# Performance work log

Measured on AMD Instinct MI355X. Metric: run time of the kernel, lower is better.

## Reference

```python
"""Hybrid streaming-encoder residual block (1 layer), parallel head groups.

Inputs:  x (BATCH, SEQ, D_MODEL) float32 plus per-layer parameters (leading DEPTH axis).
Output:  (BATCH, SEQ, D_MODEL) float32.

Layer l:
  h   = RMSNorm_pre(x)
  [B | C | u | v] = h @ W_in            (one combined input projection)
  conv group : y_a = B * conv3_causal(C * u)       8 heads x 128 ch
  pool group : y_b = per-group Linear(mean_{trailing w}(v) - v), w in {2,4,8,16}
  per-head RMSNorm of each group, per-channel scale on pool group
  x = x + RMSNorm_post( concat(y_a, y_b) @ W_out )
  x = x + RMSNorm_post2( SwiGLU( RMSNorm_pre2(x) ) )
All mixing is causal in time (hence chunk-causal for CHUNK = 64).
"""
import jax, jax.numpy as jnp
from jax import lax

D_MODEL = 2048
BATCH = 2
SEQ = 8192
DEPTH = 1

D_MIX = D_MODEL
CONV_WIDTH = D_MIX // 2
CONV_HEADS = 8
CONV_HEAD_DIM = CONV_WIDTH // CONV_HEADS
CONV_K = 3
POOL_WIDTH = D_MIX - CONV_WIDTH
POOL_WINDOWS = (2, 4, 8, 16)
N_POOL_GROUPS = len(POOL_WINDOWS)
POOL_GROUP_DIM = POOL_WIDTH // N_POOL_GROUPS
IN_PROJ_WIDTH = 3 * CONV_WIDTH + POOL_WIDTH
D_FF = ((8 * D_MODEL // 3 + 255) // 256) * 256
EPS = 1e-6


def rms_norm(x, g):
    xf = x.astype(jnp.float32)
    y = xf * lax.rsqrt(jnp.mean(xf * xf, axis=-1, keepdims=True) + EPS)
    return (y * g.astype(jnp.float32)).astype(x.dtype)


def rms_norm_plain(x):
    xf = x.astype(jnp.float32)
    y = xf * lax.rsqrt(jnp.mean(xf * xf, axis=-1, keepdims=True) + EPS)
    return y.astype(x.dtype)


def short_conv_causal(u, w):
    """Depthwise causal conv over positions. u (B,S,C), w (CONV_K, C)."""
    c = u.shape[-1]
    rhs = w[:, None, :].astype(u.dtype)
    return lax.conv_general_dilated(
        u, rhs, window_strides=(1,), padding=[(CONV_K - 1, 0)],
        dimension_numbers=("NWC", "WIO", "NWC"), feature_group_count=c)


def multiscale_pool_causal(v):
    """Trailing-window mean minus the token itself, one window per channel group.
    v (B,S,POOL_WIDTH) -> (B,S,N_POOL_GROUPS,POOL_GROUP_DIM) float32."""
    bn, s, _ = v.shape
    vg = v.reshape(bn, s, N_POOL_GROUPS, POOL_GROUP_DIM).astype(jnp.float32)
    cs = jnp.cumsum(vg, axis=1)
    pos = jnp.arange(1, s + 1, dtype=jnp.float32)
    outs = []
    for gi, w in enumerate(POOL_WINDOWS):
        c = cs[:, :, gi]
        prev = jnp.pad(c, ((0, 0), (w, 0), (0, 0)))[:, :s]
        cnt = jnp.minimum(pos, float(w))[None, :, None]
        outs.append((c - prev) / cnt - vg[:, :, gi])
    return jnp.stack(outs, axis=2)


def setup_inputs(seed: int = 0) -> dict:
    key = jax.random.key(seed)
    ks = jax.random.split(key, 16)
    L = DEPTH

    def nrm(k, shape, fan_in):
        return jax.random.normal(k, shape, jnp.float32) * (fan_in ** -0.5)

    def gain(k, shape):
        return 1.0 + 0.05 * jax.random.normal(k, shape, jnp.float32)

    return {
        "x": jax.random.normal(ks[0], (BATCH, SEQ, D_MODEL), jnp.float32),
        "ln_mix_pre": gain(ks[1], (L, D_MODEL)),
        "w_in": nrm(ks[2], (L, D_MODEL, IN_PROJ_WIDTH), D_MODEL),
        "conv_w": nrm(ks[3], (L, CONV_K, CONV_WIDTH), CONV_K),
        "pool_w": nrm(ks[4], (L, N_POOL_GROUPS, POOL_GROUP_DIM, POOL_GROUP_DIM), POOL_GROUP_DIM),
        "pool_scale": gain(ks[5], (L, POOL_WIDTH)),
        "w_out": nrm(ks[6], (L, D_MIX, D_MODEL), D_MIX),
        "ln_mix_post": gain(ks[7], (L, D_MODEL)),
        "ln_ffn_pre": gain(ks[8], (L, D_MODEL)),
        "w_gate": nrm(ks[9], (L, D_MODEL, D_FF), D_MODEL),
        "w_up": nrm(ks[10], (L, D_MODEL, D_FF), D_MODEL),
        "w_down": nrm(ks[11], (L, D_FF, D_MODEL), D_FF),
        "ln_ffn_post": gain(ks[12], (L, D_MODEL)),
    }


def reference(x, ln_mix_pre, w_in, conv_w, pool_w, pool_scale, w_out, ln_mix_post,
              ln_ffn_pre, w_gate, w_up, w_down, ln_ffn_post):
    bn, s, _ = x.shape
    for l in range(DEPTH):
        h = rms_norm(x, ln_mix_pre[l])
        proj = jnp.einsum("bsd,de->bse", h, w_in[l])
        gate_b, gate_c, u, v = jnp.split(
            proj, [CONV_WIDTH, 2 * CONV_WIDTH, 3 * CONV_WIDTH], axis=-1)

        y_conv = gate_b * short_conv_causal(gate_c * u, conv_w[l])
        y_conv = rms_norm_plain(y_conv.reshape(bn, s, CONV_HEADS, CONV_HEAD_DIM))
        y_conv = y_conv.reshape(bn, s, CONV_WIDTH)

        pooled = multiscale_pool_causal(v).astype(v.dtype)
        y_pool = jnp.einsum("bsgc,gcd->bsgd", pooled, pool_w[l])
        y_pool = rms_norm_plain(y_pool).reshape(bn, s, POOL_WIDTH) * pool_scale[l]

        mixed = jnp.concatenate([y_conv, y_pool], axis=-1)
        mix_out = jnp.einsum("bse,ed->bsd", mixed, w_out[l])
        x = x + rms_norm(mix_out, ln_mix_post[l])

        hf = rms_norm(x, ln_ffn_pre[l])
        g = jnp.einsum("bsd,df->bsf", hf, w_gate[l])
        up = jnp.einsum("bsd,df->bsf", hf, w_up[l])
        ff = jnp.einsum("bsf,fd->bsd", jax.nn.silu(g) * up, w_down[l])
        x = x + rms_norm(ff, ln_ffn_post[l])
    return x
```

## Files before the change

### kernel.hip

```cpp
#include <hip/hip_runtime.h>
#include <cstdio>
#include <cstdint>
namespace pg8 {
#define PG8_LAS __attribute__((address_space(3)))
typedef unsigned short bf16_t;
typedef short bf16x8 __attribute__((ext_vector_type(8)));
typedef float f32x4 __attribute__((ext_vector_type(4)));
typedef unsigned u32x4 __attribute__((ext_vector_type(4)));
constexpr int BM = 256, BK = 64, HALF = 128, HTB = HALF * BK * 2  , STAGE_BYTES = 8 * HTB, NXCD = 8, WGM = 8;

__host__ __device__ __forceinline__ int lds_byte(int r, int c) { const int st = (r >> 4) * 2 + (c >> 5), rr = r & 15, cc = c & 31, ob = rr * 64 + cc * 2; return st * 1024 + (ob ^ (((ob >> 9) & 1) << 5)); }
__host__ __device__ __forceinline__ void stage_rc(int b, int& R, int& C) { const int st = b / 1024, sb = b % 1024, swz = sb ^ (((sb >> 9) & 1) << 5); R = (st >> 1) * 16 + swz / 64; C = (st & 1) * 32 + (swz % 64) / 2; }
__host__ __device__ __forceinline__ int perm32(int rho) { const int n = rho >> 4, i = rho & 15; return 8 * (i >> 2) + 4 * n + (i & 3); }

struct Unit { int pm, pn; };
struct Gemm { const bf16_t* A; const bf16_t* Bt; int M, N, K; int bdiv; };
__device__ __forceinline__ int btile(const Gemm& g, const Unit& u) { return u.pn + (g.bdiv ? (u.pm / g.bdiv) * (g.N / BM) : 0); }

struct StaticOrder {
    int nM, nN, nwg, G, c;
    __host__ __device__ void init(int M, int N, int G_, int c_) { nM = M / BM; nN = N / BM; nwg = nM * nN; G = G_; c = c_; }
    __host__ __device__ bool next(int i, Unit& u) const {
        const long L = (long)i * G + c; if (L >= nwg) return false;
        int wgid = (int)L; { const int q = nwg / NXCD, r = nwg % NXCD, xcd = wgid % NXCD, off = wgid / NXCD; wgid = (xcd < r ? xcd * (q + 1) : r * (q + 1) + (xcd - r) * q) + off; }
        const int nig = WGM * nN, gid = wgid / nig, fm = gid * WGM, gsz = (nM - fm) < WGM ? (nM - fm) : WGM;
        u.pm = fm + ((wgid % nig) % gsz); u.pn = (wgid % nig) / gsz; return true;
    }
    __device__ __forceinline__ void a_ready(const Unit&) const {}
    __device__ __forceinline__ void done(const Unit&) const {}
};

__device__ __forceinline__ unsigned cvt_pk_bf16(float lo, float hi) { unsigned r; asm volatile("v_cvt_pk_bf16_f32 %0, %1, %2" : "=v"(r) : "v"(lo), "v"(hi)); return r; }

struct EpiBf16 {
    static constexpr bool PERM = true, AFTER_DRAIN = false;
    bf16_t* O; int ldc;
    __device__ __forceinline__ void operator()(const f32x4 (&acc)[2][2][4][2], const Unit& u, int wr, int wc, int fr, int fq) const {
        const int row0 = u.pm * BM + wr * 64 + fr; const int col0 = u.pn * BM + wc * 32 + 8 * fq;
#pragma unroll
        for (int ai = 0; ai < 2; ++ai)
#pragma unroll
            for (int m = 0; m < 4; ++m) { bf16_t* rowp = O + (size_t)(row0 + ai * HALF + m * 16) * ldc + col0;
#pragma unroll
                for (int bj = 0; bj < 2; ++bj) { const f32x4 v0 = acc[ai][bj][m][0], v1 = acc[ai][bj][m][1];
                    u32x4 w; w.x = cvt_pk_bf16(v0[0], v0[1]); w.y = cvt_pk_bf16(v0[2], v0[3]); w.z = cvt_pk_bf16(v1[0], v1[1]); w.w = cvt_pk_bf16(v1[2], v1[3]);
                    *(u32x4*)(rowp + bj * HALF) = w; } }
    }
// ... 16 lines not shown
    }
};

struct EpiBf16Stat {
    static constexpr bool PERM = true, AFTER_DRAIN = false;
    bf16_t* O; int ldc; float* part;
    __device__ __forceinline__ void operator()(const f32x4 (&acc)[2][2][4][2], const Unit& u, int wr, int wc, int fr, int fq) const {
        const int col0 = u.pn * BM + wc * 32 + 8 * fq;
#pragma unroll
        for (int ai = 0; ai < 2; ++ai)
#pragma unroll
            for (int m = 0; m < 4; ++m) { const int r = u.pm * BM + ai * HALF + wr * 64 + m * 16 + fr; bf16_t* rowp = O + (size_t)r * ldc + col0; float s = 0.f;
#pragma unroll
                for (int bj = 0; bj < 2; ++bj) { const f32x4 v0 = acc[ai][bj][m][0], v1 = acc[ai][bj][m][1];
                    s += ((v0[0] * v0[0] + v0[1] * v0[1]) + (v0[2] * v0[2] + v0[3] * v0[3])) + ((v1[0] * v1[0] + v1[1] * v1[1]) + (v1[2] * v1[2] + v1[3] * v1[3]));
                    u32x4 w; w.x = cvt_pk_bf16(v0[0], v0[1]); w.y = cvt_pk_bf16(v0[2], v0[3]); w.z = cvt_pk_bf16(v1[0], v1[1]); w.w = cvt_pk_bf16(v1[2], v1[3]);
                    *(u32x4*)(rowp + bj * HALF) = w; }
                s += __shfl_xor(s, 16); s += __shfl_xor(s, 32);
                if (fq == 0) part[(size_t)r * 32 + u.pn * 4 + wc] = s; }
    }
};

struct EpiPool {
    static constexpr bool PERM = true, AFTER_DRAIN = false;
    bf16_t* O; int ldc; const float* scale; PG8_LAS float* scr; float eps;
    __device__ __forceinline__ void operator()(const f32x4 (&acc)[2][2][4][2], const Unit& u, int wr, int wc, int fr, int fq) const {
        const int grp = u.pm >> 6, rb = u.pm & 63;
#pragma unroll
        for (int ai = 0; ai < 2; ++ai)
#pragma unroll
            for (int m = 0; m < 4; ++m) { float s = 0.f;
#pragma unroll
                for (int bj = 0; bj < 2; ++bj)
#pragma unroll
                    for (int n = 0; n < 2; ++n) { const f32x4 v = acc[ai][bj][m][n]; s += (v[0] * v[0] + v[1] * v[1]) + (v[2] * v[2] + v[3] * v[3]); }
                s += __shfl_xor(s, 16); s += __shfl_xor(s, 32);
                if (fq == 0) scr[(ai * HALF + wr * 64 + m * 16 + fr) * 4 + wc] = s;
                asm volatile("" ::: "memory"); }
        asm volatile("s_waitcnt lgkmcnt(0)" ::: "memory"); __builtin_amdgcn_s_barrier(); asm volatile("" ::: "memory");
        const int gc0 = grp * BM + wc * 32 + 8 * fq;
#pragma unroll
        for (int ai = 0; ai < 2; ++ai)
#pragma unroll
            for (int m = 0; m < 4; ++m) { const int rl = ai * HALF + wr * 64 + m * 16 + fr; const f32x4 p = *(const PG8_LAS f32x4*)(scr + rl * 4);
                const float rstd = __builtin_amdgcn_rsqf(((p[0] + p[1]) + (p[2] + p[3])) * (1.0f / 256.0f) + eps);
                bf16_t* rowp = O + (size_t)(rb * BM + rl) * ldc + 1024 + gc0;
#pragma unroll
                for (int bj = 0; bj < 2; ++bj) { const f32x4 s0 = *(const f32x4*)(scale + gc0 + bj * HALF), s1 = *(const f32x4*)(scale + gc0 + bj * HALF + 4);
                    const f32x4 v0 = acc[ai][bj][m][0] * rstd * s0, v1 = acc[ai][bj][m][1] * rstd * s1;
                    u32x4 w; w.x = cvt_pk_bf16(v0[0], v0[1]); w.y = cvt_pk_bf16(v0[2], v0[3]); w.z = cvt_pk_bf16(v1[0], v1[1]); w.w = cvt_pk_bf16(v1[2], v1[3]);
// ... 103 lines not shown
                for (int m = 0; m < 4; ++m)
#pragma unroll
                    for (int n = 0; n < 2; ++n) acc[a][b][m][n] = (f32x4){0.f, 0.f, 0.f, 0.f};
        cur = nxt; cA = nA; cB = nB; ++ui;
        if constexpr (ALIGN_EPI) { if (wr == 1) PG8_BAR; }
    }
    PG8_WAIT_V(0);
    if constexpr (!ALIGN_EPI) { if (wr == 0) PG8_BAR; }
    PG8_BAR;
    if constexpr (Epi::AFTER_DRAIN) { E.fused(acc, cur, wr, wc, fr, fq, lds, wid, lane); S.done(cur); }
#undef PG8_SA
#undef PG8_SB
#undef PG8_STAGE
#undef PG8_LDA
#undef PG8_LDB
#undef PG8_MMA
#undef PG8_WAIT_V
#undef PG8_WAIT_L
#undef PG8_BAR
#undef PG8_SCHED
}
}

#ifndef MK_MULTI
#define MK_MULTI 0
#endif
#ifndef REPEAT_MASK
#define REPEAT_MASK 0
#endif
#ifndef EXTRA_SYNCS
#define EXTRA_SYNCS 0
#endif
constexpr int NWAVES = 8;
constexpr int BATCH = 2, SEQ = 8192, D = 2048, CW = 1024, PW = 1024, NPROJ = 4096, FF = 5632;
constexpr int M = BATCH * SEQ;
constexpr float EPS = 1e-6f;
constexpr int NPHASE = 9;

constexpr size_t MiB = 1u << 20;
constexpr size_t WS_CTL = 0, CTL_ZERO_BYTES = 16384;
constexpr size_t WS_PART1 = 1 * MiB, WS_PART2 = 3 * MiB;
constexpr size_t WS_WD = 5 * MiB;
constexpr size_t WS_WIN = 27 * MiB;
constexpr size_t WS_WOUT = 43 * MiB;
constexpr size_t WS_WGU = 51 * MiB;
constexpr size_t WS_WPOOL = 95 * MiB;
constexpr size_t WS_H = 96 * MiB;
constexpr size_t WS_FF = 27 * MiB;
constexpr size_t WS_PROJ = 160 * MiB;
constexpr size_t WS_POOLED = 288 * MiB;
constexpr size_t WS_MIXED = 320 * MiB;
constexpr size_t WS_MIXOUT = 384 * MiB;
constexpr size_t WS_ACT = 160 * MiB;
constexpr size_t WS_END = 448 * MiB;
static_assert(WS_FF + (size_t)M * D * 2 <= WS_WPOOL && WS_ACT + (size_t)M * FF * 2 <= WS_MIXOUT && WS_MIXOUT + (size_t)M * D * 2 <= WS_END && WS_WD + (size_t)D * FF * 2 <= WS_FF, "d_ws map");

constexpr int RING_BYTES = 131072, EPI_SCR_OFF = RING_BYTES, MISC_OFF = RING_BYTES + 4096, LDS_BYTES = 147456;

#define GAS __attribute__((address_space(1)))
#define LAS __attribute__((address_space(3)))
typedef unsigned short bf16;
typedef unsigned v4u __attribute__((ext_vector_type(4)));
typedef unsigned v2u __attribute__((ext_vector_type(2)));
// ... 7 lines not shown
#pragma unroll
    for (int o = 1; o < 64; o <<= 1) v += __shfl_xor(v, o);
    return v;
}

typedef GAS unsigned gu32;
#define RLX_AGENT __ATOMIC_RELAXED, __HIP_MEMORY_SCOPE_AGENT
#define XB_TMO      128
#define XB_XCNT(j)  (256  + 64 * (j))
#define XB_XSUB(j)  (1280 + 64 * (j))
#define XB_XGEN(j)  (2304 + 64 * (j))
#define XB_TOP      3328
#define XB_TOPGEN   3392
#define XCD_BAR_WORDS 3456
#define XB_SPIN_CAP (1u << 18)

__device__ __forceinline__ unsigned xb_ld(unsigned* p)              { return __hip_atomic_load(p, __ATOMIC_RELAXED, __HIP_MEMORY_SCOPE_AGENT); }
__device__ __forceinline__ unsigned xb_add(unsigned* p, unsigned v) { return __hip_atomic_fetch_add(p, v, __ATOMIC_RELAXED, __HIP_MEMORY_SCOPE_AGENT); }
__device__ __forceinline__ unsigned xb_xcc_id() { return (unsigned)__builtin_amdgcn_s_getreg((3 << 11) | 20) & 0xFu; }
#define XB_SPIN(cond, bar) do { unsigned _sp = 0; while (cond) { __builtin_amdgcn_s_sleep(1); \
    if ((++_sp & 255u) == 0u) { if (xb_ld(&(bar)[XB_TMO])) break; if (_sp > XB_SPIN_CAP) { atomicAdd(&(bar)[XB_TMO], 1u); break; } } } } while (0)

struct XcdBarrier {
    unsigned* bar; unsigned x;
    volatile LAS unsigned* st;
};

__device__ __forceinline__ XcdBarrier xcd_barrier_post(unsigned* bar, volatile LAS unsigned* st) {
    XcdBarrier b; b.bar = bar; b.x = xb_xcc_id(); b.st = st;
    if (threadIdx.x == 0) (void)xb_add(&bar[XB_XCNT(b.x)], 1u);
    return b;
}
__device__ __forceinline__ void xcd_barrier_complete(unsigned* bar, unsigned x, unsigned& nloc, unsigned& nx) {
    const unsigned G = gridDim.x * gridDim.y * gridDim.z;
    unsigned sum, cnt, mine, sp = 0u;
    for (;;) {
        sum = 0u; cnt = 0u; mine = 0u;
#pragma unroll
        for (unsigned j = 0; j < 16; ++j) { const unsigned c = xb_ld(&bar[XB_XCNT(j)]); sum += c; cnt += (c > 0u) ? 1u : 0u; mine = (j == x) ? c : mine; }
        if (sum == G) break;
        __builtin_amdgcn_s_sleep(1);
        if ((++sp & 255u) == 0u) { if (xb_ld(&bar[XB_TMO])) break; if (sp > XB_SPIN_CAP) { atomicAdd(&bar[XB_TMO], 1u); break; } }
    }
    nloc = mine > 0u ? mine : 1u; nx = cnt > 0u ? cnt : 1u;
}

__device__ __forceinline__ void xcd_barrier(const XcdBarrier& b) {
    asm volatile("s_waitcnt vmcnt(0)" ::: "memory");
    __syncthreads();
    if (threadIdx.x == 0) {
        unsigned* bar = b.bar;
        __builtin_amdgcn_s_waitcnt(0);
        unsigned nloc = b.st[0], nx = b.st[1];
        if (nloc == 0u) { xcd_barrier_complete(bar, b.x, nloc, nx); b.st[0] = nloc; b.st[1] = nx; }
        const unsigned old = xb_add(&bar[XB_XSUB(b.x)], 1u);
        const unsigned gen = old / nloc;
        if (old + 1u == (gen + 1u) * nloc) {
            __builtin_amdgcn_fence(__ATOMIC_RELEASE, "agent");
            asm volatile("s_waitcnt vmcnt(0)" ::: "memory");
            const unsigned og = xb_add(&bar[XB_TOP], 1u);
            const unsigned tg = og / nx;
            if (og + 1u == (tg + 1u) * nx) xb_add(&bar[XB_TOPGEN], 1u);
            else XB_SPIN(xb_ld(&bar[XB_TOPGEN]) == tg, bar);
            __builtin_amdgcn_fence(__ATOMIC_ACQUIRE, "agent");
            xb_add(&bar[XB_XGEN(b.x)], 1u);
            asm volatile("s_waitcnt vmcnt(0)" ::: "memory");
        } else {
            XB_SPIN(xb_ld(&bar[XB_XGEN(b.x)]) == gen, bar);
            __builtin_amdgcn_fence(__ATOMIC_ACQUIRE, "agent");
            asm volatile("s_waitcnt vmcnt(0)" ::: "memory");
        }
    }
    __syncthreads();
}

struct Frame {
    LAS unsigned char* lds;
    int tid, lane, wave, vcu, G;
    const float *x, *g_pre, *w_in, *conv_w, *pool_w, *pool_scale, *w_out, *g_post, *g_fpre, *w_gate, *w_up, *w_down, *g_fpost;
    float* out; unsigned char* ws;
};

template <int MODE>
__device__ __forceinline__ void p0_transpose_item(const float* W, int K, int N, bf16* WT, LAS float* scr, int item, int lane) {
    const int nblk = N / 32, kb = item / nblk, nb = item % nblk, k0 = 64 * kb, n0 = 32 * nb;
    const int drow0 = MODE == 0 ? n0 : ((n0 >> 7) * 256 + (n0 & 127) + (MODE == 2 ? 128 : 0));
#pragma unroll 8
    for (int i = 0; i < 32; ++i) { const int kk = 2 * i + (lane >> 5); scr[kk * 33 + (lane & 31)] = W[(size_t)(k0 + kk) * N + n0 + (lane & 31)]; }
    LDS_WAIT(); asm volatile("" ::: "memory");
    const int c = lane & 7;
#pragma unroll
    for (int j = 0; j < 4; ++j) { const int n = (lane >> 3) + 8 * j; const LAS float* s = scr + (8 * c) * 33 + n;
        v4u o; o.x = pk2(s[0 * 33], s[1 * 33]); o.y = pk2(s[2 * 33], s[3 * 33]); o.z = pk2(s[4 * 33], s[5 * 33]); o.w = pk2(s[6 * 33], s[7 * 33]);
        *(GAS v4u*)(WT + (size_t)(drow0 + n) * K + k0 + 8 * c) = o; }
    LDS_WAIT(); asm volatile("" ::: "memory");
}

__device__ __forceinline__ void p0_prologue(Frame& F) {
    LAS float* scr = (LAS float*)(F.lds + F.wave * 16384);
    const int gw = F.vcu * NWAVES + F.wave, NGW = F.G * NWAVES;
    unsigned char* ws = F.ws;
    constexpr int I_IN = (D / 64) * (NPROJ / 32), I_OUT = (D / 64) * (D / 32), I_G = (D / 64) * (FF / 32), I_D = (FF / 64) * (D / 32), I_P1 = (256 / 64) * (256 / 32), I_P = 4 * I_P1;
    constexpr int NITEMS = I_IN + I_OUT + 2 * I_G + I_D + I_P;
    for (int it = gw; it < NITEMS; it += NGW) {
        int r = it;
        if (r < I_IN) { p0_transpose_item<0>(F.w_in, D, NPROJ, (bf16*)(ws + WS_WIN), scr, r, F.lane); continue; } r -= I_IN;
        if (r < I_OUT) { p0_transpose_item<0>(F.w_out, D, D, (bf16*)(ws + WS_WOUT), scr, r, F.lane); continue; } r -= I_OUT;
        if (r < I_G) { p0_transpose_item<1>(F.w_gate, D, FF, (bf16*)(ws + WS_WGU), scr, r, F.lane); continue; } r -= I_G;
        if (r < I_G) { p0_transpose_item<2>(F.w_up, D, FF, (bf16*)(ws + WS_WGU), scr, r, F.lane); continue; } r -= I_G;
        if (r < I_D) { p0_transpose_item<0>(F.w_down, FF, D, (bf16*)(ws + WS_WD), scr, r, F.lane); continue; } r -= I_D;
        { const int g = r / I_P1; p0_transpose_item<0>(F.pool_w + (size_t)g * 65536, 256, 256, (bf16*)(ws + WS_WPOOL) + (size_t)g * 65536, scr, r % I_P1, F.lane); }
    }
    f32x4 gv[8];
#pragma unroll
    for (int j = 0; j < 8; ++j) gv[j] = ((const GAS f32x4*)F.g_pre)[F.lane + 64 * j];
    bf16* H = (bf16*)(ws + WS_H);
    for (int m = gw; m < M; m += NGW) {
        const GAS f32x4* xr = (const GAS f32x4*)(F.x + (size_t)m * D) + F.lane;
        f32x4 v[8]; float s = 0.f;
#pragma unroll
        for (int j = 0; j < 8; ++j) { v[j] = xr[64 * j]; s += (v[j].x * v[j].x + v[j].y * v[j].y) + (v[j].z * v[j].z + v[j].w * v[j].w); }
        const float rstd = 1.0f / sqrtf(wave_sum(s) * (1.0f / D) + EPS);
        GAS v2u* o8 = (GAS v2u*)(H + (size_t)m * D) + F.lane;
#pragma unroll
        for (int j = 0; j < 8; ++j) { const f32x4 y = v[j] * rstd * gv[j]; v2u w; w.x = pk2(y.x, y.y); w.y = pk2(y.z, y.w); o8[64 * j] = w; }
    }
}

__device__ __forceinline__ void unpack16(const bf16* p, float (&f)[16]) {
    const v4u a = *(const GAS v4u*)p, b = *((const GAS v4u*)p + 1);
    f[0] = bflo(a.x); f[1] = bfhi(a.x); f[2] = bflo(a.y); f[3] = bfhi(a.y); f[4] = bflo(a.z); f[5] = bfhi(a.z); f[6] = bflo(a.w); f[7] = bfhi(a.w);
    f[8] = bflo(b.x); f[9] = bfhi(b.x); f[10] = bflo(b.y); f[11] = bfhi(b.y); f[12] = bflo(b.z); f[13] = bfhi(b.z); f[14] = bflo(b.w); f[15] = bfhi(b.w);
}
__device__ __forceinline__ void pack16_store(bf16* p, const float (&f)[16]) {
    v4u a, b; a.x = pk2(f[0], f[1]); a.y = pk2(f[2], f[3]); a.z = pk2(f[4], f[5]); a.w = pk2(f[6], f[7]);
    b.x = pk2(f[8], f[9]); b.y = pk2(f[10], f[11]); b.z = pk2(f[12], f[13]); b.w = pk2(f[14], f[15]);
    *(GAS v4u*)p = a; *((GAS v4u*)p + 1) = b;
}
__device__ __forceinline__ void p2_mixer(Frame& F) {
    const int gw = F.vcu * NWAVES + F.wave, NGW = F.G * NWAVES, l = F.lane;
    const bf16* P = (const bf16*)(F.ws + WS_PROJ);
    bf16* MIX = (bf16*)(F.ws + WS_MIXED); bf16* PO = (bf16*)(F.ws + WS_POOLED);
    float w0[16], w1[16], w2[16];
#pragma unroll
    for (int i = 0; i < 16; ++i) { w0[i] = F.conv_w[0 * CW + 16 * l + i]; w1[i] = F.conv_w[1 * CW + 16 * l + i]; w2[i] = F.conv_w[2 * CW + 16 * l + i]; }
    const int wlen = 2 << (l >> 4);
    for (int chunk = gw; chunk < M / 8; chunk += NGW) {
        const int m0 = chunk * 8, t0 = m0 % SEQ;
        {
            float cu1[16], cu2[16];
#pragma unroll
            for (int i = 0; i < 16; ++i) { cu1[i] = 0.f; cu2[i] = 0.f; }
            if (t0 > 0) {
                float c[16], u[16];
                unpack16(P + (size_t)(m0 - 1) * NPROJ + CW + 16 * l, c); unpack16(P + (size_t)(m0 - 1) * NPROJ + 2 * CW + 16 * l, u);
#pragma unroll
                for (int i = 0; i < 16; ++i) cu1[i] = c[i] * u[i];
                unpack16(P + (size_t)(m0 - 2) * NPROJ + CW + 16 * l, c); unpack16(P + (size_t)(m0 - 2) * NPROJ + 2 * CW + 16 * l, u);
#pragma unroll
                for (int i = 0; i < 16; ++i) cu2[i] = c[i] * u[i];
            }
#pragma unroll 1
            for (int r = 0; r < 8; ++r) {
                const bf16* row = P + (size_t)(m0 + r) * NPROJ + 16 * l;
                float b[16], c[16], u[16], y[16];
                unpack16(row, b); unpack16(row + CW, c); unpack16(row + 2 * CW, u);
                float ss = 0.f;
#pragma unroll
                for (int i = 0; i < 16; ++i) { const float cu0 = c[i] * u[i]; y[i] = b[i] * (w0[i] * cu2[i] + w1[i] * cu1[i] + w2[i] * cu0); ss += y[i] * y[i]; cu2[i] = cu1[i]; cu1[i] = cu0; }
                ss += __shfl_xor(ss, 1); ss += __shfl_xor(ss, 2); ss += __shfl_xor(ss, 4);
                const float rstd = 1.0f / sqrtf(ss * (1.0f / 128.0f) + EPS);
#pragma unroll
                for (int i = 0; i < 16; ++i) y[i] *= rstd;
                pack16_store(MIX + (size_t)(m0 + r) * D + 16 * l, y);
            }
        }
        {
            const bf16* vcol = P + 3 * CW + 16 * l;
            float S[16];
#pragma unroll
            for (int i = 0; i < 16; ++i) S[i] = 0.f;
#pragma unroll 1
            for (int j = 1; j < 16; ++j) if (j < wlen && t0 - j >= 0) { float v[16]; unpack16(vcol + (size_t)(m0 - j) * NPROJ, v);
#pragma unroll
                for (int i = 0; i < 16; ++i) S[i] += v[i]; }
            bf16* orow = PO + ((size_t)(l >> 4) * M + m0) * 256 + 16 * (l & 15);
#pragma unroll 1
            for (int r = 0; r < 8; ++r) {
                const int t = t0 + r; float v[16], o[16]; unpack16(vcol + (size_t)(m0 + r) * NPROJ, v);
                const int cnt = (t + 1) < wlen ? (t + 1) : wlen; const float inv = 1.0f / (float)cnt;
#pragma unroll
                for (int i = 0; i < 16; ++i) { S[i] += v[i]; o[i] = S[i] * inv - v[i]; }
                pack16_store(orow + (size_t)r * 256, o);
                if (t - wlen + 1 >= 0) { float q[16]; unpack16(vcol + (size_t)(m0 + r - wlen + 1) * NPROJ, q);
#pragma unroll
                    for (int i = 0; i < 16; ++i) S[i] -= q[i]; }
            }
        }
    }
}

__device__ __forceinline__ void ld8(const float* p, f32x4& a, f32x4& b) { a = *(const GAS f32x4*)p; b = *((const GAS f32x4*)p + 1); }
__device__ __forceinline__ void bf8(const bf16* p, f32x4& a, f32x4& b) { const v4u w = *(const GAS v4u*)p; a = (f32x4){bflo(w.x), bfhi(w.x), bflo(w.y), bfhi(w.y)}; b = (f32x4){bflo(w.z), bfhi(w.z), bflo(w.w), bfhi(w.w)}; }
__device__ __forceinline__ float sq4(const f32x4 v) { return (v.x * v.x + v.y * v.y) + (v.z * v.z + v.w * v.w); }
__device__ __forceinline__ void p5_resnorm(Frame& F) {
    const int gw = F.vcu * NWAVES + F.wave, NGW = F.G * NWAVES, l = F.lane;
    const bf16* MO = (const bf16*)(F.ws + WS_MIXOUT); const float* part = (const float*)(F.ws + WS_PART1); bf16* H = (bf16*)(F.ws + WS_H);
    f32x4 g1[4][2], g2[4][2];
#pragma unroll
    for (int j = 0; j < 4; ++j) { ld8(F.g_post + 8 * l + 512 * j, g1[j][0], g1[j][1]); ld8(F.g_fpre + 8 * l + 512 * j, g2[j][0], g2[j][1]); }
    for (int m = gw; m < M; m += NGW) {
        const float p = l < 32 ? part[(size_t)m * 32 + l] : 0.f;
        const float rstd1 = 1.0f / sqrtf(wave_sum(p) * (1.0f / D) + EPS);
        const float* xr = F.x + (size_t)m * D + 8 * l; const bf16* mr = MO + (size_t)m * D + 8 * l;
        f32x4 v[4][2]; float s = 0.f;
#pragma unroll
        for (int j = 0; j < 4; ++j) { f32x4 x0, x1, m0, m1; ld8(xr + 512 * j, x0, x1); bf8(mr + 512 * j, m0, m1);
            v[j][0] = x0 + m0 * rstd1 * g1[j][0]; v[j][1] = x1 + m1 * rstd1 * g1[j][1]; s += sq4(v[j][0]) + sq4(v[j][1]); }
        const float rstd2 = 1.0f / sqrtf(wave_sum(s) * (1.0f / D) + EPS);
        bf16* hr = H + (size_t)m * D + 8 * l;
#pragma unroll
        for (int j = 0; j < 4; ++j) { const f32x4 y0 = v[j][0] * rstd2 * g2[j][0], y1 = v[j][1] * rstd2 * g2[j][1];
            v4u w; w.x = pk2(y0.x, y0.y); w.y = pk2(y0.z, y0.w); w.z = pk2(y1.x, y1.y); w.w = pk2(y1.z, y1.w); *(GAS v4u*)(hr + 512 * j) = w; }
    }
}
__device__ __forceinline__ void p8_final(Frame& F) {
    const int gw = F.vcu * NWAVES + F.wave, NGW = F.G * NWAVES, l = F.lane;
    const bf16* MO = (const bf16*)(F.ws + WS_MIXOUT); const bf16* FFO = (const bf16*)(F.ws + WS_FF);
    const float* part1 = (const float*)(F.ws + WS_PART1); const float* part2 = (const float*)(F.ws + WS_PART2);
    f32x4 g1[4][2], g3[4][2];
#pragma unroll
    for (int j = 0; j < 4; ++j) { ld8(F.g_post + 8 * l + 512 * j, g1[j][0], g1[j][1]); ld8(F.g_fpost + 8 * l + 512 * j, g3[j][0], g3[j][1]); }
    for (int m = gw; m < M; m += NGW) {
        const float p1 = l < 32 ? part1[(size_t)m * 32 + l] : 0.f, p2 = l < 32 ? part2[(size_t)m * 32 + l] : 0.f;
        const float rstd1 = 1.0f / sqrtf(wave_sum(p1) * (1.0f / D) + EPS), rstd2 = 1.0f / sqrtf(wave_sum(p2) * (1.0f / D) + EPS);
        const float* xr = F.x + (size_t)m * D + 8 * l; const bf16* mr = MO + (size_t)m * D + 8 * l; const bf16* fr = FFO + (size_t)m * D + 8 * l;
        float* orow = F.out + (size_t)m * D + 8 * l;
#pragma unroll
        for (int j = 0; j < 4; ++j) { f32x4 x0, x1, m0, m1, f0, f1; ld8(xr + 512 * j, x0, x1); bf8(mr + 512 * j, m0, m1); bf8(fr + 512 * j, f0, f1);
            *(GAS f32x4*)(orow + 512 * j) = x0 + m0 * rstd1 * g1[j][0] + f0 * rstd2 * g3[j][0]; *((GAS f32x4*)(orow + 512 * j) + 1) = x1 + m1 * rstd1 * g1[j][1] + f1 * rstd2 * g3[j][1]; }
    }
}

__device__ __forceinline__ int opaque_int(int v) { asm volatile("" : "+s"(v)); return v; }
struct Args { const float* in[13]; float* out; unsigned char* ws; int ph_lo, ph_hi; };
__global__ void __launch_bounds__(NWAVES * 64, 2) mk_fwd(Args args) {
    extern __shared__ __attribute__((aligned(16))) unsigned char lds[];
    Frame F;
    F.lds = (LAS unsigned char*)lds;
    F.tid = threadIdx.x; F.lane = F.tid & 63; F.wave = __builtin_amdgcn_readfirstlane(F.tid >> 6);
    F.G = gridDim.x; { const int bx = blockIdx.x; F.vcu = (F.G % 8 == 0) ? (bx % 8) * (F.G / 8) + bx / 8 : bx; }
    F.x = args.in[0]; F.g_pre = args.in[1]; F.w_in = args.in[2]; F.conv_w = args.in[3]; F.pool_w = args.in[4]; F.pool_scale = args.in[5]; F.w_out = args.in[6];
    F.g_post = args.in[7]; F.g_fpre = args.in[8]; F.w_gate = args.in[9]; F.w_up = args.in[10]; F.w_down = args.in[11]; F.g_fpost = args.in[12];
    F.out = args.out; F.ws = args.ws;
    unsigned char* ws = args.ws;
    const int lo = args.ph_lo, hi = args.ph_hi;
#ifdef ONLY_PHASE
#define IN(k) ((k) == ONLY_PHASE && lo <= (k) && (k) < hi)
#else
#define IN(k) (lo <= (k) && (k) < hi)
#endif
#if MK_MULTI
#define SEAM(k) do { } while (0)
#else
    volatile LAS unsigned* MISC = (volatile LAS unsigned*)(F.lds + MISC_OFF);
    if (F.tid < 64) MISC[F.tid] = 0u;
    __syncthreads();
    const XcdBarrier bar = xcd_barrier_post((unsigned*)(ws + WS_CTL), MISC + 8);
#define GRID_SYNC() xcd_barrier(bar)
#define SEAM(k) do { if (IN(k) && IN((k) + 1)) GRID_SYNC(); } while (0)
#endif
#if MK_MULTI
#define REP(k) for (int rep_ = 0; rep_ < 1; ++rep_)
#else
#define REP(k) for (int rep_ = 0, nrep_ = (((REPEAT_MASK >> (k)) & 1) ? opaque_int(2) : 1); rep_ < nrep_; ++rep_, (rep_ < nrep_ ? GRID_SYNC() : (void)0))
#endif
    typedef pg8::bf16_t bt;
    if (IN(0)) REP(0) p0_prologue(F);
#if !MK_MULTI
    for (int e_ = 0; e_ < EXTRA_SYNCS; ++e_) GRID_SYNC();
#endif
    SEAM(0);
    if (IN(1)) REP(1) {
        pg8::Gemm g{(const bt*)(ws + WS_H), (const bt*)(ws + WS_WIN), M, NPROJ, D, 0}; pg8::StaticOrder S; S.init(M, NPROJ, F.G, (int)blockIdx.x);
        pg8::EpiBf16 E{(bt*)(ws + WS_PROJ), NPROJ};
        pg8::gemm_phase<pg8::EpiBf16, pg8::StaticOrder, true, true>(F.lds, g, S, E);
    }
    SEAM(1);
    if (IN(2)) REP(2) p2_mixer(F);
    SEAM(2);
    if (IN(3)) REP(3) {
        int kpool = 256; asm volatile("" : "+s"(kpool));
        pg8::Gemm g{(const bt*)(ws + WS_POOLED), (const bt*)(ws + WS_WPOOL), 4 * M, 256, kpool, 64}; pg8::StaticOrder S; S.init(4 * M, 256, F.G, (int)blockIdx.x);
        pg8::EpiPool E{(bt*)(ws + WS_MIXED), D, F.pool_scale, (LAS float*)(F.lds + EPI_SCR_OFF), EPS};
        pg8::gemm_phase<pg8::EpiPool, pg8::StaticOrder, true, true>(F.lds, g, S, E);
    }
    SEAM(3);
    if (IN(4)) REP(4) {
        pg8::Gemm g{(const bt*)(ws + WS_MIXED), (const bt*)(ws + WS_WOUT), M, D, D, 0}; pg8::StaticOrder S; S.init(M, D, F.G, (int)blockIdx.x);
        pg8::EpiBf16Stat E{(bt*)(ws + WS_MIXOUT), D, (float*)(ws + WS_PART1)};
        pg8::gemm_phase<pg8::EpiBf16Stat, pg8::StaticOrder, true, true>(F.lds, g, S, E);
    }
    SEAM(4);
    if (IN(5)) REP(5) p5_resnorm(F);
    SEAM(5);
    if (IN(6)) REP(6) {
        pg8::Gemm g{(const bt*)(ws + WS_H), (const bt*)(ws + WS_WGU), M, 2 * FF, D, 0}; pg8::StaticOrder S; S.init(M, 2 * FF, F.G, (int)blockIdx.x);
        pg8::EpiSwiGLU E{(bt*)(ws + WS_ACT), FF};
        pg8::gemm_phase<pg8::EpiSwiGLU, pg8::StaticOrder, true, true>(F.lds, g, S, E);
    }
    SEAM(6);
    if (IN(7)) REP(7) {
        pg8::Gemm g{(const bt*)(ws + WS_ACT), (const bt*)(ws + WS_WD), M, D, FF, 0}; pg8::StaticOrder S; S.init(M, D, F.G, (int)blockIdx.x);
        pg8::EpiBf16Stat E{(bt*)(ws + WS_FF), D, (float*)(ws + WS_PART2)};
        pg8::gemm_phase<pg8::EpiBf16Stat, pg8::StaticOrder, true, true>(F.lds, g, S, E);
    }
    SEAM(7);
    if (IN(8)) p8_final(F);
#undef IN
#undef SEAM
#undef REP
}

extern "C" void kernel_launch(void* const* d_in, const int* in_sizes, int n_in, void* d_out, int out_size, void* d_ws, size_t ws_size, hipStream_t stream) {
    static int grid = 0;
    if (grid == 0) {
        if (n_in != 13 || in_sizes[0] != M * D || out_size != M * D || ws_size < WS_END) { fprintf(stderr, "kernel_launch: shape/workspace mismatch (n_in %d, in0 %d, out %d, ws %zu, need %zu); nothing launched\n", n_in, n_in > 0 ? in_sizes[0] : -1, out_size, ws_size, (size_t)WS_END); grid = -1; return; }
        int dev = 0, cus = 0, per_cu = 0;
        if (hipGetDevice(&dev) != hipSuccess || hipDeviceGetAttribute(&cus, hipDeviceAttributeMultiprocessorCount, dev) != hipSuccess) { fprintf(stderr, "kernel_launch: device query failed\n"); grid = -1; return; }
        if (hipFuncSetAttribute((const void*)mk_fwd, hipFuncAttributeMaxDynamicSharedMemorySize, LDS_BYTES) != hipSuccess) { fprintf(stderr, "kernel_launch: hipFuncSetAttribute failed\n"); grid = -1; return; }
        if (hipOccupancyMaxActiveBlocksPerMultiprocessor(&per_cu, (const void*)mk_fwd, NWAVES * 64, LDS_BYTES) != hipSuccess || per_cu < 1) { fprintf(stderr, "kernel_launch: occupancy query says %d blocks per CU\n", per_cu); per_cu = 1; }
        (void)hipGetLastError();
        grid = cus;
    }
    if (grid < 0) return;
    Args a{};
    for (int i = 0; i < 13; ++i) a.in[i] = (const float*)d_in[i];
    a.out = (float*)d_out; a.ws = (unsigned char*)d_ws;
#if MK_MULTI
    for (int p = 0; p < NPHASE; ++p) { a.ph_lo = p; a.ph_hi = p + 1; hipLaunchKernelGGL(mk_fwd, dim3(grid), dim3(NWAVES * 64), LDS_BYTES, stream, a); }
#else
    a.ph_lo = 0; a.ph_hi = NPHASE;
    if (hipMemsetAsync((char*)d_ws + WS_CTL, 0, CTL_ZERO_BYTES, stream) != hipSuccess) { fprintf(stderr, "kernel_launch: hipMemsetAsync failed\n"); return; }
    hipLaunchKernelGGL(mk_fwd, dim3(grid), dim3(NWAVES * 64), LDS_BYTES, stream, a);
    const hipError_t e = hipPeekAtLastError();
    if (e != hipSuccess) fprintf(stderr, "kernel_launch: launch failed: %s (grid %d)\n", hipGetErrorString(e), grid);
#endif
}
```

Baseline: 1.404 ms.

## Split persistent kernel into two independent batch groups with per-group barriers

Splits the persistent megakernel into two independent workgroup groups of 128, one per batch row range. Each group runs every phase on its own half of the rows and uses its own grid barrier, so groups no longer synchronise with each other. The weight-transpose prologue is divided between the groups, with flags marking when the W_in and remaining weights are ready. Grid size goes from the CU count to 256 co-resident workgroups, and the pool epilogue moves to an after-drain fused path. The intent is to cheapen barriers and overlap phases across groups, at the cost of smaller per-group GEMMs and relying on 2 blocks per CU being co-resident.

```diff
diff --git a/kernel.hip b/kernel.hip
--- a/kernel.hip
+++ b/kernel.hip
@@ -18,11 +18,11 @@
 __device__ __forceinline__ int btile(const Gemm& g, const Unit& u) { return u.pn + (g.bdiv ? (u.pm / g.bdiv) * (g.N / BM) : 0); }
 
 struct StaticOrder {
-    int nM, nN, nwg, G, c;
-    __host__ __device__ void init(int M, int N, int G_, int c_) { nM = M / BM; nN = N / BM; nwg = nM * nN; G = G_; c = c_; }
+    int nM, nN, nwg, G, c, nxcd;
+    __host__ __device__ void init(int M, int N, int G_, int c_, int nxcd_) { nM = M / BM; nN = N / BM; nwg = nM * nN; G = G_; c = c_; nxcd = nxcd_; }
     __host__ __device__ bool next(int i, Unit& u) const {
         const long L = (long)i * G + c; if (L >= nwg) return false;
-        int wgid = (int)L; { const int q = nwg / NXCD, r = nwg % NXCD, xcd = wgid % NXCD, off = wgid / NXCD; wgid = (xcd < r ? xcd * (q + 1) : r * (q + 1) + (xcd - r) * q) + off; }
+        int wgid = (int)L; { const int q = nwg / nxcd, r = nwg % nxcd, xcd = wgid % nxcd, off = wgid / nxcd; wgid = (xcd < r ? xcd * (q + 1) : r * (q + 1) + (xcd - r) * q) + off; }
         const int nig = WGM * nN, gid = wgid / nig, fm = gid * WGM, gsz = (nM - fm) < WGM ? (nM - fm) : WGM;
         u.pm = fm + ((wgid % nig) % gsz); u.pn = (wgid % nig) / gsz; return true;
     }
@@ -85,10 +85,10 @@
 };
 
 struct EpiPool {
-    static constexpr bool PERM = true, AFTER_DRAIN = false;
-    bf16_t* O; int ldc; const float* scale; PG8_LAS float* scr; float eps;
-    __device__ __forceinline__ void operator()(const f32x4 (&acc)[2][2][4][2], const Unit& u, int wr, int wc, int fr, int fq) const {
-        const int grp = u.pm >> 6, rb = u.pm & 63;
+    static constexpr bool PERM = true, AFTER_DRAIN = true;
+    bf16_t* O; int ldc; const float* scale; PG8_LAS float* scr; float eps; int sh;
+    __device__ __forceinline__ void fused(const f32x4 (&acc)[2][2][4][2], const Unit& u, int wr, int wc, int fr, int fq, PG8_LAS unsigned char*, int, int) const {
+        const int grp = u.pm >> sh, rb = u.pm & ((1 << sh) - 1);
 #pragma unroll
         for (int ai = 0; ai < 2; ++ai)
 #pragma unroll
@@ -238,23 +238,15 @@
 }
 }
 
-#ifndef MK_MULTI
-#define MK_MULTI 0
-#endif
-#ifndef REPEAT_MASK
-#define REPEAT_MASK 0
-#endif
-#ifndef EXTRA_SYNCS
-#define EXTRA_SYNCS 0
-#endif
 constexpr int NWAVES = 8;
 constexpr int BATCH = 2, SEQ = 8192, D = 2048, CW = 1024, PW = 1024, NPROJ = 4096, FF = 5632;
 constexpr int M = BATCH * SEQ;
 constexpr float EPS = 1e-6f;
-constexpr int NPHASE = 9;
+constexpr int NGRP = 2, GW = 128, MG = SEQ;
 
 constexpr size_t MiB = 1u << 20;
-constexpr size_t WS_CTL = 0, CTL_ZERO_BYTES = 16384;
+constexpr size_t WS_CTL = 0, CTL_ZERO_BYTES = 32768;
+constexpr int CW_FLAG = 8192 - 128;
 constexpr size_t WS_PART1 = 1 * MiB, WS_PART2 = 3 * MiB;
 constexpr size_t WS_WD = 5 * MiB;
 constexpr size_t WS_WIN = 27 * MiB;
@@ -308,17 +300,16 @@
     if ((++_sp & 255u) == 0u) { if (xb_ld(&(bar)[XB_TMO])) break; if (_sp > XB_SPIN_CAP) { atomicAdd(&(bar)[XB_TMO], 1u); break; } } } } while (0)
 
 struct XcdBarrier {
-    unsigned* bar; unsigned x;
+    unsigned* bar; unsigned x; unsigned G;
     volatile LAS unsigned* st;
 };
 
-__device__ __forceinline__ XcdBarrier xcd_barrier_post(unsigned* bar, volatile LAS unsigned* st) {
-    XcdBarrier b; b.bar = bar; b.x = xb_xcc_id(); b.st = st;
+__device__ __forceinline__ XcdBarrier xcd_barrier_post(unsigned* bar, volatile LAS unsigned* st, unsigned G) {
+    XcdBarrier b; b.bar = bar; b.x = xb_xcc_id(); b.st = st; b.G = G;
     if (threadIdx.x == 0) (void)xb_add(&bar[XB_XCNT(b.x)], 1u);
     return b;
 }
-__device__ __forceinline__ void xcd_barrier_complete(unsigned* bar, unsigned x, unsigned& nloc, unsigned& nx) {
-    const unsigned G = gridDim.x * gridDim.y * gridDim.z;
+__device__ __forceinline__ void xcd_barrier_complete(unsigned* bar, unsigned x, unsigned G, unsigned& nloc, unsigned& nx) {
     unsigned sum, cnt, mine, sp = 0u;
     for (;;) {
         sum = 0u; cnt = 0u; mine = 0u;
@@ -338,7 +329,7 @@
         unsigned* bar = b.bar;
         __builtin_amdgcn_s_waitcnt(0);
         unsigned nloc = b.st[0], nx = b.st[1];
-        if (nloc == 0u) { xcd_barrier_complete(bar, b.x, nloc, nx); b.st[0] = nloc; b.st[1] = nx; }
+        if (nloc == 0u) { xcd_barrier_complete(bar, b.x, b.G, nloc, nx); b.st[0] = nloc; b.st[1] = nx; }
         const unsigned old = xb_add(&bar[XB_XSUB(b.x)], 1u);
         const unsigned gen = old / nloc;
         if (old + 1u == (gen + 1u) * nloc) {
@@ -362,7 +353,8 @@
 
 struct Frame {
     LAS unsigned char* lds;
-    int tid, lane, wave, vcu, G;
+    int tid, lane, wave;
+    int grp, c, row0;
     const float *x, *g_pre, *w_in, *conv_w, *pool_w, *pool_scale, *w_out, *g_post, *g_fpre, *w_gate, *w_up, *w_down, *g_fpost;
     float* out; unsigned char* ws;
 };
@@ -382,26 +374,35 @@
     LDS_WAIT(); asm volatile("" ::: "memory");
 }
 
-__device__ __forceinline__ void p0_prologue(Frame& F) {
+__device__ __forceinline__ void p0_win(Frame& F) {
     LAS float* scr = (LAS float*)(F.lds + F.wave * 16384);
-    const int gw = F.vcu * NWAVES + F.wave, NGW = F.G * NWAVES;
+    const int gw = F.c * NWAVES + F.wave, NGW = GW * NWAVES;
+    constexpr int I_IN = (D / 64) * (NPROJ / 32);
+    for (int it = gw; it < I_IN; it += NGW) p0_transpose_item<0>(F.w_in, D, NPROJ, (bf16*)(F.ws + WS_WIN), scr, it, F.lane);
+}
+__device__ __forceinline__ void p0_wrest(Frame& F) {
+    LAS float* scr = (LAS float*)(F.lds + F.wave * 16384);
+    const int gw = F.c * NWAVES + F.wave, NGW = GW * NWAVES;
     unsigned char* ws = F.ws;
-    constexpr int I_IN = (D / 64) * (NPROJ / 32), I_OUT = (D / 64) * (D / 32), I_G = (D / 64) * (FF / 32), I_D = (FF / 64) * (D / 32), I_P1 = (256 / 64) * (256 / 32), I_P = 4 * I_P1;
-    constexpr int NITEMS = I_IN + I_OUT + 2 * I_G + I_D + I_P;
+    constexpr int I_OUT = (D / 64) * (D / 32), I_G = (D / 64) * (FF / 32), I_D = (FF / 64) * (D / 32), I_P1 = (256 / 64) * (256 / 32), I_P = 4 * I_P1;
+    constexpr int NITEMS = I_OUT + 2 * I_G + I_D + I_P;
     for (int it = gw; it < NITEMS; it += NGW) {
         int r = it;
-        if (r < I_IN) { p0_transpose_item<0>(F.w_in, D, NPROJ, (bf16*)(ws + WS_WIN), scr, r, F.lane); continue; } r -= I_IN;
+        if (r < I_P) { const int g = r / I_P1; p0_transpose_item<0>(F.pool_w + (size_t)g * 65536, 256, 256, (bf16*)(ws + WS_WPOOL) + (size_t)g * 65536, scr, r % I_P1, F.lane); continue; } r -= I_P;
         if (r < I_OUT) { p0_transpose_item<0>(F.w_out, D, D, (bf16*)(ws + WS_WOUT), scr, r, F.lane); continue; } r -= I_OUT;
         if (r < I_G) { p0_transpose_item<1>(F.w_gate, D, FF, (bf16*)(ws + WS_WGU), scr, r, F.lane); continue; } r -= I_G;
         if (r < I_G) { p0_transpose_item<2>(F.w_up, D, FF, (bf16*)(ws + WS_WGU), scr, r, F.lane); continue; } r -= I_G;
-        if (r < I_D) { p0_transpose_item<0>(F.w_down, FF, D, (bf16*)(ws + WS_WD), scr, r, F.lane); continue; } r -= I_D;
-        { const int g = r / I_P1; p0_transpose_item<0>(F.pool_w + (size_t)g * 65536, 256, 256, (bf16*)(ws + WS_WPOOL) + (size_t)g * 65536, scr, r % I_P1, F.lane); }
-    }
+        p0_transpose_item<0>(F.w_down, FF, D, (bf16*)(ws + WS_WD), scr, r, F.lane);
+    }
+}
+__device__ __forceinline__ void p0_hrows(Frame& F) {
+    const int gw = F.c * NWAVES + F.wave, NGW = GW * NWAVES;
     f32x4 gv[8];
 #pragma unroll
     for (int j = 0; j < 8; ++j) gv[j] = ((const GAS f32x4*)F.g_pre)[F.lane + 64 * j];
-    bf16* H = (bf16*)(ws + WS_H);
-    for (int m = gw; m < M; m += NGW) {
+    bf16* H = (bf16*)(F.ws + WS_H);
+    for (int mm = gw; mm < MG; mm += NGW) {
+        const int m = F.row0 + mm;
         const GAS f32x4* xr = (const GAS f32x4*)(F.x + (size_t)m * D) + F.lane;
         f32x4 v[8]; float s = 0.f;
 #pragma unroll
@@ -424,15 +425,15 @@
     *(GAS v4u*)p = a; *((GAS v4u*)p + 1) = b;
 }
 __device__ __forceinline__ void p2_mixer(Frame& F) {
-    const int gw = F.vcu * NWAVES + F.wave, NGW = F.G * NWAVES, l = F.lane;
+    const int gw = F.c * NWAVES + F.wave, NGW = GW * NWAVES, l = F.lane;
     const bf16* P = (const bf16*)(F.ws + WS_PROJ);
-    bf16* MIX = (bf16*)(F.ws + WS_MIXED); bf16* PO = (bf16*)(F.ws + WS_POOLED);
+    bf16* MIX = (bf16*)(F.ws + WS_MIXED); bf16* PO = (bf16*)(F.ws + WS_POOLED) + (size_t)F.grp * 4 * MG * 256;
     float w0[16], w1[16], w2[16];
 #pragma unroll
     for (int i = 0; i < 16; ++i) { w0[i] = F.conv_w[0 * CW + 16 * l + i]; w1[i] = F.conv_w[1 * CW + 16 * l + i]; w2[i] = F.conv_w[2 * CW + 16 * l + i]; }
     const int wlen = 2 << (l >> 4);
-    for (int chunk = gw; chunk < M / 8; chunk += NGW) {
-        const int m0 = chunk * 8, t0 = m0 % SEQ;
+    for (int chunk = gw; chunk < MG / 8; chunk += NGW) {
+        const int t0 = chunk * 8, m0 = F.row0 + t0;
         {
             float cu1[16], cu2[16];
 #pragma unroll
@@ -470,7 +471,7 @@
             for (int j = 1; j < 16; ++j) if (j < wlen && t0 - j >= 0) { float v[16]; unpack16(vcol + (size_t)(m0 - j) * NPROJ, v);
 #pragma unroll
                 for (int i = 0; i < 16; ++i) S[i] += v[i]; }
-            bf16* orow = PO + ((size_t)(l >> 4) * M + m0) * 256 + 16 * (l & 15);
+            bf16* orow = PO + ((size_t)(l >> 4) * MG + t0) * 256 + 16 * (l & 15);
 #pragma unroll 1
             for (int r = 0; r < 8; ++r) {
                 const int t = t0 + r; float v[16], o[16]; unpack16(vcol + (size_t)(m0 + r) * NPROJ, v);
@@ -490,12 +491,13 @@
 __device__ __forceinline__ void bf8(const bf16* p, f32x4& a, f32x4& b) { const v4u w = *(const GAS v4u*)p; a = (f32x4){bflo(w.x), bfhi(w.x), bflo(w.y), bfhi(w.y)}; b = (f32x4){bflo(w.z), bfhi(w.z), bflo(w.w), bfhi(w.w)}; }
 __device__ __forceinline__ float sq4(const f32x4 v) { return (v.x * v.x + v.y * v.y) + (v.z * v.z + v.w * v.w); }
 __device__ __forceinline__ void p5_resnorm(Frame& F) {
-    const int gw = F.vcu * NWAVES + F.wave, NGW = F.G * NWAVES, l = F.lane;
+    const int gw = F.c * NWAVES + F.wave, NGW = GW * NWAVES, l = F.lane;
     const bf16* MO = (const bf16*)(F.ws + WS_MIXOUT); const float* part = (const float*)(F.ws + WS_PART1); bf16* H = (bf16*)(F.ws + WS_H);
     f32x4 g1[4][2], g2[4][2];
 #pragma unroll
     for (int j = 0; j < 4; ++j) { ld8(F.g_post + 8 * l + 512 * j, g1[j][0], g1[j][1]); ld8(F.g_fpre + 8 * l + 512 * j, g2[j][0], g2[j][1]); }
-    for (int m = gw; m < M; m += NGW) {
+    for (int mm = gw; mm < MG; mm += NGW) {
+        const int m = F.row0 + mm;
         const float p = l < 32 ? part[(size_t)m * 32 + l] : 0.f;
         const float rstd1 = 1.0f / sqrtf(wave_sum(p) * (1.0f / D) + EPS);
         const float* xr = F.x + (size_t)m * D + 8 * l; const bf16* mr = MO + (size_t)m * D + 8 * l;
@@ -511,13 +513,14 @@
     }
 }
 __device__ __forceinline__ void p8_final(Frame& F) {
-    const int gw = F.vcu * NWAVES + F.wave, NGW = F.G * NWAVES, l = F.lane;
+    const int gw = F.c * NWAVES + F.wave, NGW = GW * NWAVES, l = F.lane;
     const bf16* MO = (const bf16*)(F.ws + WS_MIXOUT); const bf16* FFO = (const bf16*)(F.ws + WS_FF);
     const float* part1 = (const float*)(F.ws + WS_PART1); const float* part2 = (const float*)(F.ws + WS_PART2);
     f32x4 g1[4][2], g3[4][2];
 #pragma unroll
     for (int j = 0; j < 4; ++j) { ld8(F.g_post + 8 * l + 512 * j, g1[j][0], g1[j][1]); ld8(F.g_fpost + 8 * l + 512 * j, g3[j][0], g3[j][1]); }
-    for (int m = gw; m < M; m += NGW) {
+    for (int mm = gw; mm < MG; mm += NGW) {
+        const int m = F.row0 + mm;
         const float p1 = l < 32 ? part1[(size_t)m * 32 + l] : 0.f, p2 = l < 32 ? part2[(size_t)m * 32 + l] : 0.f;
         const float rstd1 = 1.0f / sqrtf(wave_sum(p1) * (1.0f / D) + EPS), rstd2 = 1.0f / sqrtf(wave_sum(p2) * (1.0f / D) + EPS);
         const float* xr = F.x + (size_t)m * D + 8 * l; const bf16* mr = MO + (size_t)m * D + 8 * l; const bf16* fr = FFO + (size_t)m * D + 8 * l;
@@ -528,84 +531,80 @@
     }
 }
 
-__device__ __forceinline__ int opaque_int(int v) { asm volatile("" : "+s"(v)); return v; }
-struct Args { const float* in[13]; float* out; unsigned char* ws; int ph_lo, ph_hi; };
+__device__ __forceinline__ void flag_set(unsigned* flag) { __hip_atomic_store(flag, 1u, __ATOMIC_RELAXED, __HIP_MEMORY_SCOPE_AGENT); }
+__device__ __forceinline__ void flag_wait(unsigned* flag, unsigned* tmo) {
+    if (threadIdx.x == 0) {
+        unsigned sp = 0u;
+        while (xb_ld(flag) == 0u) { __builtin_amdgcn_s_sleep(2); if ((++sp & 255u) == 0u) { if (xb_ld(tmo)) break; if (sp > XB_SPIN_CAP) { atomicAdd(tmo, 1u); break; } } }
+        __builtin_amdgcn_fence(__ATOMIC_ACQUIRE, "agent");
+        asm volatile("s_waitcnt vmcnt(0)" ::: "memory");
+    }
+    __syncthreads();
+}
+
+struct Args { const float* in[13]; float* out; unsigned char* ws; };
 __global__ void __launch_bounds__(NWAVES * 64, 2) mk_fwd(Args args) {
     extern __shared__ __attribute__((aligned(16))) unsigned char lds[];
     Frame F;
     F.lds = (LAS unsigned char*)lds;
     F.tid = threadIdx.x; F.lane = F.tid & 63; F.wave = __builtin_amdgcn_readfirstlane(F.tid >> 6);
-    F.G = gridDim.x; { const int bx = blockIdx.x; F.vcu = (F.G % 8 == 0) ? (bx % 8) * (F.G / 8) + bx / 8 : bx; }
+    { const int bx = blockIdx.x; F.grp = (bx & 7) >> 2; F.c = (bx >> 3) * 4 + (bx & 3); F.row0 = F.grp * MG; }
     F.x = args.in[0]; F.g_pre = args.in[1]; F.w_in = args.in[2]; F.conv_w = args.in[3]; F.pool_w = args.in[4]; F.pool_scale = args.in[5]; F.w_out = args.in[6];
     F.g_post = args.in[7]; F.g_fpre = args.in[8]; F.w_gate = args.in[9]; F.w_up = args.in[10]; F.w_down = args.in[11]; F.g_fpost = args.in[12];
     F.out = args.out; F.ws = args.ws;
     unsigned char* ws = args.ws;
-    const int lo = args.ph_lo, hi = args.ph_hi;
-#ifdef ONLY_PHASE
-#define IN(k) ((k) == ONLY_PHASE && lo <= (k) && (k) < hi)
-#else
-#define IN(k) (lo <= (k) && (k) < hi)
-#endif
-#if MK_MULTI
-#define SEAM(k) do { } while (0)
-#else
+    unsigned* ctl = (unsigned*)(ws + WS_CTL);
     volatile LAS unsigned* MISC = (volatile LAS unsigned*)(F.lds + MISC_OFF);
     if (F.tid < 64) MISC[F.tid] = 0u;
     __syncthreads();
-    const XcdBarrier bar = xcd_barrier_post((unsigned*)(ws + WS_CTL), MISC + 8);
-#define GRID_SYNC() xcd_barrier(bar)
-#define SEAM(k) do { if (IN(k) && IN((k) + 1)) GRID_SYNC(); } while (0)
+    const XcdBarrier bar = xcd_barrier_post(ctl + 4096 * F.grp, MISC + 8, (unsigned)GW);
+    unsigned* flagA = ctl + CW_FLAG; unsigned* flagB = ctl + CW_FLAG + 64; unsigned* tmo = ctl + 4096 * F.grp + XB_TMO;
+#define BAR() xcd_barrier(bar)
+    typedef pg8::bf16_t bt;
+    const size_t r0 = (size_t)F.row0;
+    if (F.grp == 0) { p0_win(F); p0_hrows(F); BAR(); if (F.c == 0 && F.tid == 0) flag_set(flagA); }
+    else { p0_wrest(F); BAR(); if (F.c == 0 && F.tid == 0) flag_set(flagB); p0_hrows(F); BAR(); flag_wait(flagA, tmo); }
+#ifndef PHMASK
+#define PHMASK 0x1ff
 #endif
-#if MK_MULTI
-#define REP(k) for (int rep_ = 0; rep_ < 1; ++rep_)
-#else
-#define REP(k) for (int rep_ = 0, nrep_ = (((REPEAT_MASK >> (k)) & 1) ? opaque_int(2) : 1); rep_ < nrep_; ++rep_, (rep_ < nrep_ ? GRID_SYNC() : (void)0))
-#endif
-    typedef pg8::bf16_t bt;
-    if (IN(0)) REP(0) p0_prologue(F);
-#if !MK_MULTI
-    for (int e_ = 0; e_ < EXTRA_SYNCS; ++e_) GRID_SYNC();
-#endif
-    SEAM(0);
-    if (IN(1)) REP(1) {
-        pg8::Gemm g{(const bt*)(ws + WS_H), (const bt*)(ws + WS_WIN), M, NPROJ, D, 0}; pg8::StaticOrder S; S.init(M, NPROJ, F.G, (int)blockIdx.x);
-        pg8::EpiBf16 E{(bt*)(ws + WS_PROJ), NPROJ};
+    if (PHMASK & 2) {
+        pg8::Gemm g{(const bt*)(ws + WS_H) + r0 * D, (const bt*)(ws + WS_WIN), MG, NPROJ, D, 0}; pg8::StaticOrder S; S.init(MG, NPROJ, GW, F.c, 4);
+        pg8::EpiBf16 E{(bt*)(ws + WS_PROJ) + r0 * NPROJ, NPROJ};
         pg8::gemm_phase<pg8::EpiBf16, pg8::StaticOrder, true, true>(F.lds, g, S, E);
     }
-    SEAM(1);
-    if (IN(2)) REP(2) p2_mixer(F);
-    SEAM(2);
-    if (IN(3)) REP(3) {
+    BAR();
+    if (PHMASK & 4) p2_mixer(F);
+    BAR();
+    if (F.grp == 0) flag_wait(flagB, tmo);
+    if (PHMASK & 8) {
         int kpool = 256; asm volatile("" : "+s"(kpool));
-        pg8::Gemm g{(const bt*)(ws + WS_POOLED), (const bt*)(ws + WS_WPOOL), 4 * M, 256, kpool, 64}; pg8::StaticOrder S; S.init(4 * M, 256, F.G, (int)blockIdx.x);
-        pg8::EpiPool E{(bt*)(ws + WS_MIXED), D, F.pool_scale, (LAS float*)(F.lds + EPI_SCR_OFF), EPS};
-        pg8::gemm_phase<pg8::EpiPool, pg8::StaticOrder, true, true>(F.lds, g, S, E);
-    }
-    SEAM(3);
-    if (IN(4)) REP(4) {
-        pg8::Gemm g{(const bt*)(ws + WS_MIXED), (const bt*)(ws + WS_WOUT), M, D, D, 0}; pg8::StaticOrder S; S.init(M, D, F.G, (int)blockIdx.x);
-        pg8::EpiBf16Stat E{(bt*)(ws + WS_MIXOUT), D, (float*)(ws + WS_PART1)};
+        pg8::Gemm g{(const bt*)(ws + WS_POOLED) + (size_t)F.grp * 4 * MG * 256, (const bt*)(ws + WS_WPOOL), 4 * MG, 256, kpool, MG / 256}; pg8::StaticOrder S; S.init(4 * MG, 256, GW, F.c, 4);
+        pg8::EpiPool E{(bt*)(ws + WS_MIXED) + r0 * D, D, F.pool_scale, (LAS float*)(F.lds + EPI_SCR_OFF), EPS, 5};
+        pg8::gemm_phase<pg8::EpiPool, pg8::StaticOrder, false, true>(F.lds, g, S, E);
+    }
+    BAR();
+    if (PHMASK & 16) {
+        pg8::Gemm g{(const bt*)(ws + WS_MIXED) + r0 * D, (const bt*)(ws + WS_WOUT), MG, D, D, 0}; pg8::StaticOrder S; S.init(MG, D, GW, F.c, 4);
+        pg8::EpiBf16Stat E{(bt*)(ws + WS_MIXOUT) + r0 * D, D, (float*)(ws + WS_PART1) + r0 * 32};
         pg8::gemm_phase<pg8::EpiBf16Stat, pg8::StaticOrder, true, true>(F.lds, g, S, E);
     }
-    SEAM(4);
-    if (IN(5)) REP(5) p5_resnorm(F);
-    SEAM(5);
-    if (IN(6)) REP(6) {
-        pg8::Gemm g{(const bt*)(ws + WS_H), (const bt*)(ws + WS_WGU), M, 2 * FF, D, 0}; pg8::StaticOrder S; S.init(M, 2 * FF, F.G, (int)blockIdx.x);
-        pg8::EpiSwiGLU E{(bt*)(ws + WS_ACT), FF};
+    BAR();
+    if (PHMASK & 32) p5_resnorm(F);
+    BAR();
+    if (PHMASK & 64) {
+        pg8::Gemm g{(const bt*)(ws + WS_H) + r0 * D, (const bt*)(ws + WS_WGU), MG, 2 * FF, D, 0}; pg8::StaticOrder S; S.init(MG, 2 * FF, GW, F.c, 4);
+        pg8::EpiSwiGLU E{(bt*)(ws + WS_ACT) + r0 * FF, FF};
         pg8::gemm_phase<pg8::EpiSwiGLU, pg8::StaticOrder, true, true>(F.lds, g, S, E);
     }
-    SEAM(6);
-    if (IN(7)) REP(7) {
-        pg8::Gemm g{(const bt*)(ws + WS_ACT), (const bt*)(ws + WS_WD), M, D, FF, 0}; pg8::StaticOrder S; S.init(M, D, F.G, (int)blockIdx.x);
-        pg8::EpiBf16Stat E{(bt*)(ws + WS_FF), D, (float*)(ws + WS_PART2)};
+    BAR();
+    if (PHMASK & 128) {
+        pg8::Gemm g{(const bt*)(ws + WS_ACT) + r0 * FF, (const bt*)(ws + WS_WD), MG, D, FF, 0}; pg8::StaticOrder S; S.init(MG, D, GW, F.c, 4);
+        pg8::EpiBf16Stat E{(bt*)(ws + WS_FF) + r0 * D, D, (float*)(ws + WS_PART2) + r0 * 32};
         pg8::gemm_phase<pg8::EpiBf16Stat, pg8::StaticOrder, true, true>(F.lds, g, S, E);
     }
-    SEAM(7);
-    if (IN(8)) p8_final(F);
-#undef IN
-#undef SEAM
-#undef REP
+    BAR();
+    if (PHMASK & 256) p8_final(F);
+#undef BAR
 }
 
 extern "C" void kernel_launch(void* const* d_in, const int* in_sizes, int n_in, void* d_out, int out_size, void* d_ws, size_t ws_size, hipStream_t stream) {
@@ -617,19 +616,15 @@
         if (hipFuncSetAttribute((const void*)mk_fwd, hipFuncAttributeMaxDynamicSharedMemorySize, LDS_BYTES) != hipSuccess) { fprintf(stderr, "kernel_launch: hipFuncSetAttribute failed\n"); grid = -1; return; }
         if (hipOccupancyMaxActiveBlocksPerMultiprocessor(&per_cu, (const void*)mk_fwd, NWAVES * 64, LDS_BYTES) != hipSuccess || per_cu < 1) { fprintf(stderr, "kernel_launch: occupancy query says %d blocks per CU\n", per_cu); per_cu = 1; }
         (void)hipGetLastError();
-        grid = cus;
+        if (cus * per_cu < NGRP * GW) { fprintf(stderr, "kernel_launch: needs %d co-resident workgroups, the device holds %d; nothing launched\n", NGRP * GW, cus * per_cu); grid = -1; return; }
+        grid = NGRP * GW;
     }
     if (grid < 0) return;
     Args a{};
     for (int i = 0; i < 13; ++i) a.in[i] = (const float*)d_in[i];
     a.out = (float*)d_out; a.ws = (unsigned char*)d_ws;
-#if MK_MULTI
-    for (int p = 0; p < NPHASE; ++p) { a.ph_lo = p; a.ph_hi = p + 1; hipLaunchKernelGGL(mk_fwd, dim3(grid), dim3(NWAVES * 64), LDS_BYTES, stream, a); }
-#else
-    a.ph_lo = 0; a.ph_hi = NPHASE;
     if (hipMemsetAsync((char*)d_ws + WS_CTL, 0, CTL_ZERO_BYTES, stream) != hipSuccess) { fprintf(stderr, "kernel_launch: hipMemsetAsync failed\n"); return; }
     hipLaunchKernelGGL(mk_fwd, dim3(grid), dim3(NWAVES * 64), LDS_BYTES, stream, a);
     const hipError_t e = hipPeekAtLastError();
     if (e != hipSuccess) fprintf(stderr, "kernel_launch: launch failed: %s (grid %d)\n", hipGetErrorString(e), grid);
-#endif
-}
+}
```

Result: faster. 1.367 ms (-2.6%).
